# Optimization experiments

Measured on AMD Instinct MI355X. Metric: run time of the kernel, lower is better.

The kernel has to match this reference:

```python
"""Bidirectional hybrid encoder trunk: DEPTH pre-RMSNorm residual layers.

Each layer:
  xn = RMSNorm(x)
  [cq | ckv | k_rope | u | gate_logits] = xn @ W_in       (one combined input projection)
  branch A: multi-head latent attention (low-rank q / kv latents, decoupled shared rotary key,
            per-head QK RMS-norm, no mask) -> concat heads -> W_attn_up -> D_MODEL
  branch B: bidirectional S5 diagonal complex state-space layer (groups of 16 channels share a
            64-dim complex state, ZOH discretisation, associative scan forward and backward,
            y = Re(C_f s_f) + Re(C_b s_b) + D*u) -> GELU -> GLU to D_MODEL
  h = x + W_o( sigmoid(g_A) * A + sigmoid(g_B) * B )
  out = h + SwiGLU(RMSNorm(h))
Input  x: (BATCH, SEQ, D_MODEL) float32.  Output: (BATCH, SEQ, D_MODEL).
"""
import math
import jax
import jax.numpy as jnp
from jax import lax

D_MODEL = 1024
BATCH = 2
SEQ = 16384
DEPTH = 2

N_HEADS = 8
Q_LORA = 256
KV_LORA = 128
QK_NOPE = 64
QK_ROPE = 32
QK_DIM = QK_NOPE + QK_ROPE
V_DIM = 64
ATTN_WIDTH = N_HEADS * V_DIM
ROPE_THETA = 10000.0
Q_BLOCK = 128

D_SSM = 512
GROUP_CH = 16
N_GROUPS = D_SSM // GROUP_CH
STATE = 64
DT_MIN = 0.001
DT_MAX = 0.1

D_FF = ((8 * D_MODEL + 3 * 256 - 1) // (3 * 256)) * 256

IN_COLS = Q_LORA + KV_LORA + QK_ROPE + D_SSM + 2 * D_MODEL

EPS = 1e-6


def _rmsnorm(x, g):
    xf = x.astype(jnp.float32)
    y = xf * lax.rsqrt(jnp.mean(xf * xf, axis=-1, keepdims=True) + EPS)
    return (y * g.astype(jnp.float32)).astype(x.dtype)


def _rope(x, cos, sin):
    half = x.shape[-1] // 2
    x1, x2 = x[..., :half], x[..., half:]
    c = cos[None, :, None, :].astype(x.dtype)
    s = sin[None, :, None, :].astype(x.dtype)
    return jnp.concatenate([x1 * c - x2 * s, x2 * c + x1 * s], axis=-1)


def _mla(cq, ckv, k_rope, cos, sin, q_lat_g, w_uq, kv_lat_g, w_uk, w_uv, q_norm_g, k_norm_g):
    bsz, seq, _ = cq.shape
    cq = _rmsnorm(cq, q_lat_g)
    ckv = _rmsnorm(ckv, kv_lat_g)
    q = (cq @ w_uq).reshape(bsz, seq, N_HEADS, QK_DIM)
    k_nope = (ckv @ w_uk).reshape(bsz, seq, N_HEADS, QK_NOPE)
    v = (ckv @ w_uv).reshape(bsz, seq, N_HEADS, V_DIM)
    k_r = jnp.broadcast_to(k_rope[:, :, None, :], (bsz, seq, N_HEADS, QK_ROPE))
    k = jnp.concatenate([k_nope, k_r], axis=-1)
    q = _rmsnorm(q, q_norm_g)
    k = _rmsnorm(k, k_norm_g)
    q = jnp.concatenate([q[..., :QK_NOPE], _rope(q[..., QK_NOPE:], cos, sin)], axis=-1)
    k = jnp.concatenate([k[..., :QK_NOPE], _rope(k[..., QK_NOPE:], cos, sin)], axis=-1)
    scale = 1.0 / math.sqrt(QK_DIM)
    n_blk = seq // Q_BLOCK
    qb = q.reshape(bsz, n_blk, Q_BLOCK, N_HEADS, QK_DIM).transpose(1, 0, 2, 3, 4)

    def attend(qi):
        s = jnp.einsum('bqhd,bkhd->bhqk', qi, k, preferred_element_type=jnp.float32) * scale
        p = jax.nn.softmax(s, axis=-1)
        return jnp.einsum('bhqk,bkhv->bqhv', p.astype(v.dtype), v)

    o = lax.map(attend, qb)
    return o.transpose(1, 0, 2, 3, 4).reshape(bsz, seq, ATTN_WIDTH)


def _scan_combine(left, right):
    a1, b1 = left
    a2, b2 = right
    return a1 * a2, a2 * b1 + b2


def _s5_bidir(u, lam_re, lam_im, log_dt, b_re, b_im, c_re, c_im, d_skip):
    bsz, seq, _ = u.shape
    uf = u.astype(jnp.float32)
    ug = uf.reshape(bsz, seq, N_GROUPS, GROUP_CH).astype(jnp.complex64)
    y = d_skip.astype(jnp.float32) * uf
    for direction in range(2):
        lam = lax.complex(lam_re[direction].astype(jnp.float32), lam_im[direction].astype(jnp.float32))
        dt = jnp.exp(log_dt[direction].astype(jnp.float32))[:, None]
        lam_bar = jnp.exp(lam * dt)
        bmat = lax.complex(b_re[direction].astype(jnp.float32), b_im[direction].astype(jnp.float32))
        b_bar = ((lam_bar - 1.0) / lam)[..., None] * bmat
        bu = jnp.einsum('bsgc,gpc->bsgp', ug, b_bar)
        a = jnp.broadcast_to(lam_bar[None, None], (1, seq, N_GROUPS, STATE))
        _, states = lax.associative_scan(_scan_combine, (a, bu), reverse=(direction == 1), axis=1)
        cmat = lax.complex(c_re[direction].astype(jnp.float32), c_im[direction].astype(jnp.float32))
        y = y + jnp.real(jnp.einsum('bsgp,gcp->bsgc', states, cmat)).reshape(bsz, seq, D_SSM)
    return y.astype(u.dtype)


def _swiglu(x, w_gate, w_up, w_down):
    return (jax.nn.silu(x @ w_gate) * (x @ w_up)) @ w_down


def setup_inputs(seed: int = 0) -> dict:
    key = jax.random.key(seed)
    ks = jax.random.split(key, 32)

    def nrm(k, shape, fan_in):
        return jax.random.normal(k, shape, jnp.float32) * (fan_in ** -0.5)

    def gain(k, shape):
        return 1.0 + 0.02 * jax.random.normal(k, shape, jnp.float32)

    L = DEPTH
    n_idx = jnp.arange(STATE, dtype=jnp.float32)
    lam_re = -0.5 + 0.01 * jax.random.normal(ks[15], (L, 2, N_GROUPS, STATE), jnp.float32)
    lam_im = math.pi * n_idx + 0.01 * jax.random.normal(ks[16], (L, 2, N_GROUPS, STATE), jnp.float32)
    log_dt = jax.random.uniform(ks[17], (L, 2, N_GROUPS), jnp.float32,
                                minval=math.log(DT_MIN), maxval=math.log(DT_MAX))
    return {
        "x": jax.random.normal(ks[0], (BATCH, SEQ, D_MODEL), jnp.float32),
        "norm1_g": gain(ks[1], (L, D_MODEL)),
        "w_in": nrm(ks[2], (L, D_MODEL, IN_COLS), D_MODEL),
        "q_lat_g": gain(ks[3], (L, Q_LORA)),
        "w_uq": nrm(ks[4], (L, Q_LORA, N_HEADS * QK_DIM), Q_LORA),
        "kv_lat_g": gain(ks[5], (L, KV_LORA)),
        "w_uk": nrm(ks[6], (L, KV_LORA, N_HEADS * QK_NOPE), KV_LORA),
        "w_uv": nrm(ks[7], (L, KV_LORA, N_HEADS * V_DIM), KV_LORA),
        "q_norm_g": gain(ks[8], (L, QK_DIM)),
        "k_norm_g": gain(ks[9], (L, QK_DIM)),
        "w_attn_up": nrm(ks[10], (L, ATTN_WIDTH, D_MODEL), ATTN_WIDTH),
        "ssm_lam_re": lam_re,
        "ssm_lam_im": lam_im,
        "ssm_log_dt": log_dt,
        "ssm_b_re": nrm(ks[11], (L, 2, N_GROUPS, STATE, GROUP_CH), 2 * GROUP_CH),
        "ssm_b_im": nrm(ks[12], (L, 2, N_GROUPS, STATE, GROUP_CH), 2 * GROUP_CH),
        "ssm_c_re": nrm(ks[13], (L, 2, N_GROUPS, GROUP_CH, STATE), 2 * STATE),
        "ssm_c_im": nrm(ks[14], (L, 2, N_GROUPS, GROUP_CH, STATE), 2 * STATE),
        "ssm_d": jax.random.normal(ks[18], (L, D_SSM), jnp.float32),
        "w_glu": nrm(ks[19], (L, D_SSM, 2 * D_MODEL), D_SSM),
        "w_o": nrm(ks[20], (L, D_MODEL, D_MODEL), D_MODEL),
        "norm2_g": gain(ks[21], (L, D_MODEL)),
        "w_ffn_gate": nrm(ks[22], (L, D_MODEL, D_FF), D_MODEL),
        "w_ffn_up": nrm(ks[23], (L, D_MODEL, D_FF), D_MODEL),
        "w_ffn_down": nrm(ks[24], (L, D_FF, D_MODEL), D_FF),
    }


def reference(x, norm1_g, w_in, q_lat_g, w_uq, kv_lat_g, w_uk, w_uv, q_norm_g, k_norm_g,
              w_attn_up, ssm_lam_re, ssm_lam_im, ssm_log_dt, ssm_b_re, ssm_b_im, ssm_c_re,
              ssm_c_im, ssm_d, w_glu, w_o, norm2_g, w_ffn_gate, w_ffn_up, w_ffn_down):
    seq = x.shape[1]
    inv_freq = 1.0 / (ROPE_THETA ** (jnp.arange(0, QK_ROPE, 2, dtype=jnp.float32) / QK_ROPE))
    ang = jnp.arange(seq, dtype=jnp.float32)[:, None] * inv_freq[None, :]
    cos, sin = jnp.cos(ang), jnp.sin(ang)

    o1 = Q_LORA
    o2 = o1 + KV_LORA
    o3 = o2 + QK_ROPE
    o4 = o3 + D_SSM
    o5 = o4 + D_MODEL
    for l in range(DEPTH):
        xn = _rmsnorm(x, norm1_g[l])
        proj = xn @ w_in[l]
        cq, ckv, k_rope = proj[..., :o1], proj[..., o1:o2], proj[..., o2:o3]
        u = proj[..., o3:o4]
        gate_a = jax.nn.sigmoid(proj[..., o4:o5])
        gate_b = jax.nn.sigmoid(proj[..., o5:])

        attn = _mla(cq, ckv, k_rope, cos, sin, q_lat_g[l], w_uq[l], kv_lat_g[l], w_uk[l],
                    w_uv[l], q_norm_g[l], k_norm_g[l])
        branch_a = attn @ w_attn_up[l]

        y = _s5_bidir(u, ssm_lam_re[l], ssm_lam_im[l], ssm_log_dt[l], ssm_b_re[l], ssm_b_im[l],
                      ssm_c_re[l], ssm_c_im[l], ssm_d[l])
        z = jax.nn.gelu(y) @ w_glu[l]
        branch_b = z[..., :D_MODEL] * jax.nn.sigmoid(z[..., D_MODEL:])

        x = x + (gate_a * branch_a + gate_b * branch_b) @ w_o[l]
        x = x + _swiglu(_rmsnorm(x, norm2_g[l]), w_ffn_gate[l], w_ffn_up[l], w_ffn_down[l])
    return x
```

## Files before the change

kernel.hip:

```cpp
#include <hip/hip_runtime.h>
#include <hip/hip_cooperative_groups.h>
#include <cstdio>
#include <cstdint>
namespace cg = cooperative_groups;

#define LAS __attribute__((address_space(3)))
typedef unsigned short bf16_t;
typedef short bf16x8 __attribute__((ext_vector_type(8)));
typedef short s16x4 __attribute__((ext_vector_type(4)));
typedef float f32x4 __attribute__((ext_vector_type(4)));
typedef float f32x2 __attribute__((ext_vector_type(2)));
typedef float f32x16 __attribute__((ext_vector_type(16)));
typedef unsigned u32x4 __attribute__((ext_vector_type(4)));
typedef unsigned u32x2 __attribute__((ext_vector_type(2)));

constexpr int DM = 1024, BATCH = 2, SEQ = 16384, M = BATCH * SEQ, DEPTH = 2;
constexpr int NH = 8, QKD = 96, VD = 64;
constexpr int NG = 32, ST = 64;
constexpr int DFF = 2816;
constexpr int INC = 2976;
constexpr int PROJ_N = 3072;
constexpr int LDQ = 768, LDKV = 1280;
constexpr float EPS = 1e-6f;
constexpr int CHUNK = 512, NCH = SEQ / CHUNK;
// ... 51 lines not shown
        u.pm = fm + ((wgid % nig) % gsz); u.pn = (wgid % nig) / gsz; return true;
    }
};

typedef f32x4 Acc[2][2][4][2];

struct EpiBf {
    static constexpr bool PERM = true;
    bf16_t* O; int ldc; int sig_from;
    __device__ __forceinline__ void operator()(const Acc& acc, const Unit& u, int wr, int wc, int fr, int fq) const {
        const int row0 = u.pm * BM + wr * 64 + fr, col0 = u.pn * BM + wc * 32 + 8 * fq; const bool sg = u.pn >= sig_from;
#pragma unroll
        for (int ai = 0; ai < 2; ++ai)
#pragma unroll
            for (int m = 0; m < 4; ++m) { bf16_t* rowp = O + (size_t)(row0 + ai * HALF + m * 16) * ldc + col0;
#pragma unroll
                for (int bj = 0; bj < 2; ++bj) { f32x4 v0 = acc[ai][bj][m][0], v1 = acc[ai][bj][m][1];
                    if (sg) {
#pragma unroll
                        for (int i = 0; i < 4; ++i) { v0[i] = sigm(v0[i]); v1[i] = sigm(v1[i]); } }
                    u32x4 w; w.x = cvt_pk_bf16(v0[0], v0[1]); w.y = cvt_pk_bf16(v0[2], v0[3]); w.z = cvt_pk_bf16(v1[0], v1[1]); w.w = cvt_pk_bf16(v1[2], v1[3]);
                    *(u32x4*)(rowp + bj * HALF) = w; }
                asm volatile("" ::: "memory"); }
    }
};
template <int MODE> struct EpiPair {
    static constexpr bool PERM = true;
    bf16_t* O; int ldc; const bf16_t* gate; int ldg, goff;
    __device__ __forceinline__ void operator()(const Acc& acc, const Unit& u, int wr, int wc, int fr, int fq) const {
        const int row0 = u.pm * BM + wr * 64 + fr, j00 = u.pn * 128 + wc * 16 + 4 * fq;
#pragma unroll
        for (int ai = 0; ai < 2; ++ai)
#pragma unroll
            for (int m = 0; m < 4; ++m) { const size_t row = (size_t)(row0 + ai * HALF + m * 16);
#pragma unroll
                for (int bj = 0; bj < 2; ++bj) { const int j0 = j00 + bj * 64; const f32x4 a = acc[ai][bj][m][0], b = acc[ai][bj][m][1]; float o[4];
                    if (MODE == 0) { const u32x2 gw = *(const u32x2*)(gate + row * ldg + goff + j0);
                        const float g0 = bf_lo(gw.x), g1 = bf_hi(gw.x), g2 = bf_lo(gw.y), g3 = bf_hi(gw.y);
                        o[0] = g0 * a[0] * sigm(b[0]); o[1] = g1 * a[1] * sigm(b[1]); o[2] = g2 * a[2] * sigm(b[2]); o[3] = g3 * a[3] * sigm(b[3]);
                    } else {
#pragma unroll
                        for (int i = 0; i < 4; ++i) o[i] = a[i] * sigm(a[i]) * b[i]; }
                    u32x2 w; w.x = cvt_pk_bf16(o[0], o[1]); w.y = cvt_pk_bf16(o[2], o[3]);
                    *(u32x2*)(O + row * ldc + j0) = w; }
                asm volatile("" ::: "memory"); }
    }
};
struct EpiGateAcc {
    static constexpr bool PERM = true;
    bf16_t* O; int ldc; const bf16_t* gate; int ldg, goff;
    __device__ __forceinline__ void operator()(const Acc& acc, const Unit& u, int wr, int wc, int fr, int fq) const {
        const int row0 = u.pm * BM + wr * 64 + fr, col0 = u.pn * BM + wc * 32 + 8 * fq;
#pragma unroll
        for (int ai = 0; ai < 2; ++ai) {
            u32x4 gw[4][2], mw[4][2];
#pragma unroll
            for (int m = 0; m < 4; ++m) { const size_t row = (size_t)(row0 + ai * HALF + m * 16);
#pragma unroll
                for (int bj = 0; bj < 2; ++bj) { const int col = col0 + bj * HALF; gw[m][bj] = *(const u32x4*)(gate + row * ldg + goff + col); mw[m][bj] = *(const u32x4*)(O + row * ldc + col); } }
#pragma unroll
            for (int m = 0; m < 4; ++m) { const size_t row = (size_t)(row0 + ai * HALF + m * 16);
#pragma unroll
                for (int bj = 0; bj < 2; ++bj) { const int col = col0 + bj * HALF; const f32x4 v0 = acc[ai][bj][m][0], v1 = acc[ai][bj][m][1];
                    const u32x4 g_ = gw[m][bj], m_ = mw[m][bj]; u32x4 w;
                    w.x = cvt_pk_bf16(bf_lo(g_.x) * v0[0] + bf_lo(m_.x), bf_hi(g_.x) * v0[1] + bf_hi(m_.x));
                    w.y = cvt_pk_bf16(bf_lo(g_.y) * v0[2] + bf_lo(m_.y), bf_hi(g_.y) * v0[3] + bf_hi(m_.y));
                    w.z = cvt_pk_bf16(bf_lo(g_.z) * v1[0] + bf_lo(m_.z), bf_hi(g_.z) * v1[1] + bf_hi(m_.z));
                    w.w = cvt_pk_bf16(bf_lo(g_.w) * v1[2] + bf_lo(m_.w), bf_hi(g_.w) * v1[3] + bf_hi(m_.w));
                    *(u32x4*)(O + row * ldc + col) = w; } }
            asm volatile("" ::: "memory"); }
    }
};
struct EpiRes {
    static constexpr bool PERM = false;
    const float* base; float* out;
    __device__ __forceinline__ void operator()(const Acc& acc, const Unit& u, int wr, int wc, int fr, int fq) const {
        const int row0 = u.pm * BM + wr * 64 + fr, col0 = u.pn * BM + wc * 32 + 4 * fq;
#pragma unroll
        for (int ai = 0; ai < 2; ++ai) {
            f32x4 bs[4][2][2];
#pragma unroll
            for (int m = 0; m < 4; ++m) { const size_t off = (size_t)(row0 + ai * HALF + m * 16) * DM + col0;
#pragma unroll
                for (int bj = 0; bj < 2; ++bj)
#pragma unroll
                    for (int n = 0; n < 2; ++n) bs[m][bj][n] = *(const f32x4*)(base + off + bj * HALF + n * 16); }
#pragma unroll
            for (int m = 0; m < 4; ++m) { const size_t off = (size_t)(row0 + ai * HALF + m * 16) * DM + col0;
#pragma unroll
                for (int bj = 0; bj < 2; ++bj)
#pragma unroll
                    for (int n = 0; n < 2; ++n) *(f32x4*)(out + off + bj * HALF + n * 16) = bs[m][bj][n] + acc[ai][bj][m][n]; }
            asm volatile("" ::: "memory"); }
    }
};

template <class Epi>
__device__ __forceinline__ void gemm_phase(LAS unsigned char* lds, const Gemm g, const StaticOrder& S, const Epi& E) {
    int tid = threadIdx.x; asm volatile("" : "+v"(tid));
    const int wid = __builtin_amdgcn_readfirstlane(tid >> 6), lane = tid & 63, wr = wid >> 2, wc = wid & 3, fr = lane & 15, fq = lane >> 4;
    const int K = g.K, nt = K / BK, lda = g.lda;
    unsigned voffA[2], voffB[2];
#pragma unroll
    for (int i = 0; i < 2; ++i) { int R, C; stage_rc(tid * 16 + i * 8192, R, C); const int Rb = Epi::PERM ? ((R & ~31) + perm32(R & 31)) : R;
        voffA[i] = (unsigned)(R * lda + C) * 2u; voffB[i] = (unsigned)(Rb * K + C) * 2u; }
    const size_t kstep = (size_t)(BK * 2);
    const size_t hA = (size_t)HALF * lda * 2, hB = (size_t)HALF * K * 2;
    const size_t tA = 2 * hA, tB = 2 * hB;
    const unsigned ldsw = (unsigned)wid * 1024u;
    const int aoff = lds_byte(wr * 64 + fr, fq * 8), boff = lds_byte(wc * 32 + fr, fq * 8);
#define PG8_SA(b, h) (((b) * 2 + (h)) * HTB)
#define PG8_SB(b, h) ((4 + (b) * 2 + (h)) * HTB)
#define PG8_STAGE(bufoff, gbase, voff) do { _Pragma("unroll") for (int _i = 0; _i < 2; ++_i) \
        __builtin_amdgcn_global_load_lds((const unsigned*)((const char*)(gbase) + (voff)[_i]), (LAS unsigned*)(lds + (bufoff) + ldsw + _i * 8192), 16, 0, 0); } while (0)
#define PG8_LDA(dst, b, h) do { _Pragma("unroll") for (int m = 0; m < 4; ++m) _Pragma("unroll") for (int k = 0; k < 2; ++k) dst[m][k] = *(const LAS bf16x8*)(lds + PG8_SA(b, h) + aoff + m * 2048 + k * 1024); } while (0)
#define PG8_LDB(dst, b, h) do { _Pragma("unroll") for (int n = 0; n < 2; ++n) _Pragma("unroll") for (int k = 0; k < 2; ++k) dst[n][k] = *(const LAS bf16x8*)(lds + PG8_SB(b, h) + boff + n * 2048 + k * 1024); } while (0)
#define PG8_MMA(ai, bj, At, Bt) do { __builtin_amdgcn_s_setprio(1); _Pragma("unroll") for (int m = 0; m < 4; ++m) _Pragma("unroll") for (int n = 0; n < 2; ++n) _Pragma("unroll") for (int k = 0; k < 2; ++k) \
        acc[ai][bj][m][n] = __builtin_amdgcn_mfma_f32_16x16x32_bf16(Bt[n][k], At[m][k], acc[ai][bj][m][n], 0, 0, 0); __builtin_amdgcn_s_setprio(0); } while (0)
#define PG8_WAIT_V(n) asm volatile("s_waitcnt vmcnt(" #n ")" ::: "memory")
#define PG8_WAIT_L(n) asm volatile("s_waitcnt lgkmcnt(" #n ")" ::: "memory")
#define PG8_BAR __builtin_amdgcn_s_barrier()
#define PG8_SCHED __builtin_amdgcn_sched_barrier(0)
    Unit cur, nxt; int ui = 0;
    if (!S.next(0, cur)) return;
    Acc acc;
#pragma unroll
    for (int a = 0; a < 2; ++a)
#pragma unroll
        for (int b = 0; b < 2; ++b)
#pragma unroll
            for (int m = 0; m < 4; ++m)
#pragma unroll
                for (int n = 0; n < 2; ++n) acc[a][b][m][n] = (f32x4){0.f, 0.f, 0.f, 0.f};
    bf16x8 At[4][2], B0[2][2], B1[2][2];
    const char* cA = (const char*)g.A + (size_t)cur.pm * tA; const char* cB = (const char*)g.Bt + (size_t)cur.pn * tB;
    PG8_STAGE(PG8_SB(0, 0), cB, voffB); PG8_STAGE(PG8_SB(0, 1), cB + hB, voffB); PG8_STAGE(PG8_SA(0, 0), cA, voffA); PG8_STAGE(PG8_SA(0, 1), cA + hA, voffA);
    if (wr == 1) PG8_BAR;
    PG8_WAIT_V(2); PG8_BAR;
    PG8_STAGE(PG8_SB(1, 0), cB + kstep, voffB); PG8_STAGE(PG8_SA(1, 0), cA + kstep, voffA); PG8_STAGE(PG8_SB(1, 1), cB + hB + kstep, voffB);
    PG8_WAIT_V(6); PG8_BAR;
    for (;;) {
        const bool has_next = S.next(ui + 1, nxt);
        const char* nA = has_next ? (const char*)g.A + (size_t)nxt.pm * tA : cA; const char* nB = has_next ? (const char*)g.Bt + (size_t)nxt.pn * tB : cB;
        for (int t = 0; t < nt; t += 2) {
            const bool last = (t == nt - 2);
            const char* a1 = cA + (size_t)(t + 1) * kstep;
// ... 131 lines not shown
    const int kst0 = KSWZ(kr0, kcc0 * 16), kst1 = KSWZ(kr1, kcc1 * 16), vst = v_st(vr, vc);
    const int vb0 = (int)(uintptr_t)V_lds + v_rd_base(lane);
    struct { bf16x8 v, k0, k1; } sr_[2];
#define SLOAD(i, kk0) do { sr_[i].v = *reinterpret_cast<const bf16x8*>(&Vh[(long)((kk0) + vr) * LDKV + vc]); \
    sr_[i].k0 = *reinterpret_cast<const bf16x8*>(&Kh[(long)((kk0) + kr0) * LDKV + kcc0 * 8]); \
    sr_[i].k1 = *reinterpret_cast<const bf16x8*>(&Kh[(long)((kk0) + kr1) * LDKV + kcc1 * 8]); } while (0)
#define SWRITE(b, i) do { *(bf16x8*)(V_lds + (b) * SHM_V + vst) = sr_[i].v; \
    *(bf16x8*)(K_lds + (b) * SHM_K + kst0) = sr_[i].k0; \
    if (k1ok) *(bf16x8*)(K_lds + (b) * SHM_K + kst1) = sr_[i].k1; } while (0)
#define SWAIT() asm volatile("s_waitcnt vmcnt(3)" ::: "memory")
#define RESC(a) do { if (__any((a) < 1.f)) { if (hi == 0) al_l[r32] = (a); asm volatile("s_waitcnt lgkmcnt(0)" ::: "memory"); \
    _Pragma("unroll") for (int d = 0; d < 2; ++d) _Pragma("unroll") for (int r = 0; r < 16; ++r) o[d][r] *= al_l[crow(r, hi)]; } } while (0)
    f32x16 pA0, pA1, pB0, pB1; float alA, alB; bf16x8 pa0, pa1, pa2, pa3; const int NT = seq / KVBLK;
    constexpr int SE = 0, SO = 1;
    SLOAD(SE, 0); asm volatile("s_waitcnt vmcnt(0)" ::: "memory"); SWRITE(0, SE); __syncthreads();
    qkt(pA0, pA1, K_lds, qr, negm, r32, hi); partialSM(pA0, pA1, mhat, negm, alA);
    SLOAD(SO, KVBLK); SLOAD(SE, 2 * KVBLK);
    SWAIT(); SWRITE(1, SO); __syncthreads();
    for (int j = 1; j + 1 < NT; j += 2) {
        SBAR(); qkt(pB0, pB1, K_lds + SHM_K, qr, negm, r32, hi);
        finishSM(pA0, pA1, alA, l_reg, pa0, pa1, pa2, pa3); SBAR();
        SLOAD(SO, (j + 2) * KVBLK); SBAR();
        pv_d0(o, vb0, pa0, pa1, pa2, pa3); partialSM(pB0, pB1, mhat, negm, alB);
        __syncthreads(); SWAIT(); SWRITE(0, SE);
        RESC(alB); __syncthreads();
        SBAR(); qkt(pA0, pA1, K_lds, qr, negm, r32, hi);
        finishSM(pB0, pB1, alB, l_reg, pa0, pa1, pa2, pa3); SBAR();
        { const int jn = (j + 3 < NT) ? (j + 3) : (NT - 1); SLOAD(SE, jn * KVBLK); } SBAR();
        pv_d0(o, vb0 + (int)SHM_V, pa0, pa1, pa2, pa3); partialSM(pA0, pA1, mhat, negm, alA);
        __syncthreads(); SWAIT(); SWRITE(1, SO);
        RESC(alA); __syncthreads();
    }
    SBAR(); qkt(pB0, pB1, K_lds + SHM_K, qr, negm, r32, hi);
    finishSM(pA0, pA1, alA, l_reg, pa0, pa1, pa2, pa3); SBAR();
    pv_d0(o, vb0, pa0, pa1, pa2, pa3); partialSM(pB0, pB1, mhat, negm, alB);
    __syncthreads(); RESC(alB);
    finishSM(pB0, pB1, alB, l_reg, pa0, pa1, pa2, pa3); SBAR();
    pv_d0(o, vb0 + (int)SHM_V, pa0, pa1, pa2, pa3);
    if (hi == 0) li_l[r32] = l_reg; asm volatile("s_waitcnt lgkmcnt(0)" ::: "memory");
    float rli[16];
#pragma unroll
    for (int r = 0; r < 16; ++r) rli[r] = __builtin_amdgcn_rcpf(li_l[crow(r, hi)]);
    bf16_t* Ow = Ob + (long)(wid * QBLK) * LDQ;
#pragma unroll
    for (int r = 0; r < 16; ++r) { int orow = crow(r, hi);
#pragma unroll
        for (int d0 = 0; d0 < 2; ++d0) Ow[(long)orow * LDQ + d0 * 32 + r32] = f2bf(o[d0][r] * rli[r]); }
#undef SLOAD
#undef SWRITE
#undef SWAIT
#undef RESC
}

__device__ __forceinline__ void partialSM_abs(f32x16& p0, f32x16& p1, float& mhat, float& alpha) {
    float pmax = p0[0], pmb = p1[0];
#pragma unroll
    for (int r = 1; r < 16; ++r) { pmax = fmaxf(pmax, p0[r]); pmb = fmaxf(pmb, p1[r]); }
    pmax = fmaxf(pmax, pmb);
    { auto rr = __builtin_amdgcn_permlane32_swap(__float_as_uint(pmax), __float_as_uint(pmax), false, false);
      pmax = fmaxf(__uint_as_float(rr[0]), __uint_as_float(rr[1])); }
    alpha = 1.f;
    if (__builtin_expect(!__all((pmax - mhat <= THRL) && (mhat == 0.f)), 0)) {
        const float rel = pmax - mhat;
        if (rel > THRL) { mhat += rel; alpha = __builtin_amdgcn_exp2f(-rel); }
#pragma unroll
        for (int r = 0; r < 16; ++r) { p0[r] -= mhat; p1[r] -= mhat; }
    }
#pragma unroll
    for (int r = 0; r < 16; ++r) p0[r] = __builtin_amdgcn_exp2f(p0[r]);
}
constexpr int PP_LDS = 3 * (int)SHM_K + 3 * (int)SHM_V + 8 * 64 * 4;
__device__ __forceinline__ void attn_pp(const bf16_t* Qb, const bf16_t* __restrict__ Kh, const bf16_t* __restrict__ Vh, bf16_t* Ob, const int ldo, int seq, char* lds) {
    int tid = threadIdx.x; asm volatile("" : "+v"(tid));
    const int wid = tid >> 6, lane = tid & 63, r32 = lane & 31, hi = lane >> 5;
    const int half = __builtin_amdgcn_readfirstlane(wid >> 2);
    char* K_lds = lds; char* V_lds = lds + 3 * SHM_K;
    float* ws = (float*)(lds + 3 * SHM_K + 3 * SHM_V) + wid * 64; float* li_l = ws; float* al_l = ws + 32;
    float mhat = 0.f, l_reg = 0; f32x16 o[2] = {}; bf16x8 qr[6];
    const bf16_t* Qw = Qb + (long)(wid * QBLK + r32) * LDQ + hi * 8;
#pragma unroll
    for (int d0 = 0; d0 < 6; ++d0) qr[d0] = *reinterpret_cast<const bf16x8*>(Qw + d0 * 16);
    const int kc0 = tid, kc1 = (tid < 256) ? 512 + tid : tid;
    const int kr0 = kc0 / 12, kcc0 = kc0 % 12, kr1 = kc1 / 12, kcc1 = kc1 % 12;
    const bool k1ok = tid < 256;
    const int vr = tid >> 3, vc = (tid & 7) * 8;
    const int kst0 = KSWZ(kr0, kcc0 * 16), kst1 = KSWZ(kr1, kcc1 * 16), vst = v_st(vr, vc);
    const int vb0 = (int)(uintptr_t)V_lds + v_rd_base(lane);
    bf16x8 gk0, gk1, gv;
    bf16x8 kf[12];
    s16x4 vl[2][4], vh[2][4];
#define KREAD(slot) do { const char* Ks_ = K_lds + (slot) * (int)SHM_K; _Pragma("unroll") for (int d0 = 0; d0 < 6; ++d0) { const int cb = (d0 * 16 + hi * 8) * 2; \
    kf[2 * d0] = *reinterpret_cast<const bf16x8*>(Ks_ + KSWZ(r32, cb)); kf[2 * d0 + 1] = *reinterpret_cast<const bf16x8*>(Ks_ + KSWZ(32 + r32, cb)); } } while (0)
#define VISSUE0(vb_) do { const int vb__ = (vb_); \
    vl[0][0] = tr_read<v_rd_off(0, 0, 0)>(vb__); vh[0][0] = tr_read<v_rd_off(0, 0, 1)>(vb__); vl[0][1] = tr_read<v_rd_off(0, 1, 0)>(vb__); vh[0][1] = tr_read<v_rd_off(0, 1, 1)>(vb__); \
    vl[0][2] = tr_read<v_rd_off(0, 2, 0)>(vb__); vh[0][2] = tr_read<v_rd_off(0, 2, 1)>(vb__); vl[0][3] = tr_read<v_rd_off(0, 3, 0)>(vb__); vh[0][3] = tr_read<v_rd_off(0, 3, 1)>(vb__); } while (0)
#define VISSUE1(vb_) do { const int vb__ = (vb_); \
    vl[1][0] = tr_read<v_rd_off(1, 0, 0)>(vb__); vh[1][0] = tr_read<v_rd_off(1, 0, 1)>(vb__); vl[1][1] = tr_read<v_rd_off(1, 1, 0)>(vb__); vh[1][1] = tr_read<v_rd_off(1, 1, 1)>(vb__); \
    vl[1][2] = tr_read<v_rd_off(1, 2, 0)>(vb__); vh[1][2] = tr_read<v_rd_off(1, 2, 1)>(vb__); vl[1][3] = tr_read<v_rd_off(1, 3, 0)>(vb__); vh[1][3] = tr_read<v_rd_off(1, 3, 1)>(vb__); } while (0)
#define VPK(d, k) (bf16x8){vl[d][k][0], vl[d][k][1], vl[d][k][2], vl[d][k][3], vh[d][k][0], vh[d][k][1], vh[d][k][2], vh[d][k][3]}
#define PVMMA0() do { asm volatile("s_waitcnt lgkmcnt(8)" ::: "memory"); SBAR(); \
    o[0] = __builtin_amdgcn_mfma_f32_32x32x16_bf16(pa0, VPK(0, 0), o[0], 0, 0, 0); o[0] = __builtin_amdgcn_mfma_f32_32x32x16_bf16(pa1, VPK(0, 1), o[0], 0, 0, 0); \
    o[0] = __builtin_amdgcn_mfma_f32_32x32x16_bf16(pa2, VPK(0, 2), o[0], 0, 0, 0); o[0] = __builtin_amdgcn_mfma_f32_32x32x16_bf16(pa3, VPK(0, 3), o[0], 0, 0, 0); SBAR(); } while (0)
#define PVMMA1() do { asm volatile("s_waitcnt lgkmcnt(0)" ::: "memory"); SBAR(); \
    o[1] = __builtin_amdgcn_mfma_f32_32x32x16_bf16(pa0, VPK(1, 0), o[1], 0, 0, 0); o[1] = __builtin_amdgcn_mfma_f32_32x32x16_bf16(pa1, VPK(1, 1), o[1], 0, 0, 0); \
    o[1] = __builtin_amdgcn_mfma_f32_32x32x16_bf16(pa2, VPK(1, 2), o[1], 0, 0, 0); o[1] = __builtin_amdgcn_mfma_f32_32x32x16_bf16(pa3, VPK(1, 3), o[1], 0, 0, 0); } while (0)
#define QKREG(D0A, D0B) do { _Pragma("unroll") for (int d0 = (D0A); d0 < (D0B); ++d0) { p0 = __builtin_amdgcn_mfma_f32_32x32x16_bf16(kf[2 * d0], qr[d0], p0, 0, 0, 0); p1 = __builtin_amdgcn_mfma_f32_32x32x16_bf16(kf[2 * d0 + 1], qr[d0], p1, 0, 0, 0); } } while (0)
#define LOADK(kk0) do { gk0 = *reinterpret_cast<const bf16x8*>(&Kh[(long)((kk0) + kr0) * LDKV + kcc0 * 8]); gk1 = *reinterpret_cast<const bf16x8*>(&Kh[(long)((kk0) + kr1) * LDKV + kcc1 * 8]); } while (0)
#define LOADV(kk0) do { gv = *reinterpret_cast<const bf16x8*>(&Vh[(long)((kk0) + vr) * LDKV + vc]); } while (0)
#define WRITEK(slot) do { *(bf16x8*)(K_lds + (slot) * (int)SHM_K + kst0) = gk0; if (k1ok) *(bf16x8*)(K_lds + (slot) * (int)SHM_K + kst1) = gk1; } while (0)
#define WRITEV(slot) do { *(bf16x8*)(V_lds + (slot) * (int)SHM_V + vst) = gv; } while (0)
#define BARRIER() do { asm volatile("s_waitcnt lgkmcnt(0)" ::: "memory"); __builtin_amdgcn_s_barrier(); asm volatile("" ::: "memory"); SBAR(); } while (0)
#define RESC(a) do { if (__any((a) < 1.f)) { if (hi == 0) al_l[r32] = (a); asm volatile("s_waitcnt lgkmcnt(0)" ::: "memory"); \
    _Pragma("unroll") for (int d = 0; d < 2; ++d) _Pragma("unroll") for (int r = 0; r < 16; ++r) o[d][r] *= al_l[crow(r, hi)]; } } while (0)
    const int NT = seq / KVBLK;
    LOADK(0); asm volatile("s_waitcnt vmcnt(0)" ::: "memory"); WRITEK(0);
    LOADK(KVBLK); asm volatile("s_waitcnt vmcnt(0)" ::: "memory"); WRITEK(1);
    BARRIER();
    KREAD(0);
    LOADK(2 * KVBLK); LOADV(0);
    if (half == 1) BARRIER();
    f32x16 p0, p1; float alpha; bf16x8 pa0, pa1, pa2, pa3;
    int s0 = 0, s1 = 1, s2 = 2;
    for (int i = 0; i < NT; ++i) {
        if (i > 0) VISSUE0(vb0 + s2 * (int)SHM_V);
        SBAR();
        p0 = f32x16{}; p1 = f32x16{};
        QKREG(0, 3);
        SBAR();
        if (i > 0) VISSUE1(vb0 + s2 * (int)SHM_V);
        SBAR();
        QKREG(3, 6);
        SBAR();
        if (i > 0) { PVMMA0(); PVMMA1(); }
        asm volatile("s_waitcnt vmcnt(0)" ::: "memory");
        WRITEK(s2); WRITEV(s0);
        BARRIER();
        if (i + 1 < NT) KREAD(s1);
        { const int tk = (i + 3 < NT) ? i + 3 : NT - 1, tv = (i + 1 < NT) ? i + 1 : NT - 1; LOADK(tk * KVBLK); LOADV(tv * KVBLK); }
        partialSM_abs(p0, p1, mhat, alpha);
        finishSM(p0, p1, alpha, l_reg, pa0, pa1, pa2, pa3);
        RESC(alpha);
        BARRIER();
        { const int t = s0; s0 = s1; s1 = s2; s2 = t; }
    }
    VISSUE0(vb0 + s2 * (int)SHM_V); VISSUE1(vb0 + s2 * (int)SHM_V); PVMMA0(); PVMMA1();
    BARRIER();
    if (half == 0) BARRIER();
    if (hi == 0) li_l[r32] = l_reg; asm volatile("s_waitcnt lgkmcnt(0)" ::: "memory");
    float rli[16];
#pragma unroll
    for (int r = 0; r < 16; ++r) rli[r] = __builtin_amdgcn_rcpf(li_l[crow(r, hi)]);
    bf16_t* Ow = Ob + (long)(wid * QBLK) * ldo;
#pragma unroll
    for (int r = 0; r < 16; ++r) { int orow = crow(r, hi);
#pragma unroll
        for (int d0 = 0; d0 < 2; ++d0) Ow[(long)orow * ldo + d0 * 32 + r32] = f2bf(o[d0][r] * rli[r]); }
#undef KREAD
#undef VISSUE0
#undef VISSUE1
#undef VPK
#undef PVMMA0
#undef PVMMA1
#undef QKREG
#undef LOADK
#undef LOADV
#undef WRITEK
#undef WRITEV
#undef BARRIER
#undef RESC
}
#undef KSWZ
#undef SBAR
}

__device__ __forceinline__ float wsrc(const Args& a, int mat, int l, int k, int n) {
    switch (mat) {
    case 0: { const int s = (n < 416) ? n : ((n < 512) ? -1 : n - 96);
              return s < 0 ? 0.f : a.in[2][((size_t)l * DM + k) * INC + s] * a.in[1][l * DM + k]; }
    case 1: return a.in[4][((size_t)l * 256 + k) * 768 + n] * a.in[3][l * 256 + k];
    case 2: { const float g = a.in[5][l * 128 + k];
              if (n < 768) { const int h = n / 96, j = n % 96; return j < 64 ? a.in[6][((size_t)l * 128 + k) * 512 + h * 64 + j] * g : 0.f; }
              return a.in[7][((size_t)l * 128 + k) * 512 + (n - 768)] * g; }
    case 3: return a.in[10][((size_t)l * 512 + k) * 1024 + n];
    case 4: { const int s = ((n >> 2) & 1) * 1024 + (n >> 3) * 4 + (n & 3); return a.in[19][((size_t)l * 512 + k) * 2048 + s]; }
    case 5: return a.in[20][((size_t)l * 1024 + k) * 1024 + n];
    case 6: { const int j = (n >> 3) * 4 + (n & 3); const float* w = ((n >> 2) & 1) ? a.in[23] : a.in[22];
              return w[((size_t)l * 1024 + k) * DFF + j] * a.in[21][l * 1024 + k]; }
    default: return a.in[24][((size_t)l * DFF + k) * 1024 + n];
    }
}
__device__ __forceinline__ void transpose_item(const Args& a, int mat, int l, int Kd, int Nd, bf16_t* WT, LAS float* scr, int item, int lane) {
    const int nblk = Nd / 32, kb = item / nblk, nb = item % nblk, k0 = 64 * kb, n0 = 32 * nb;
    float tv[32];
#pragma unroll
// ... 448 lines not shown
            bf16_t* Qb = Q + ((size_t)b * SEQ + (size_t)qb * 256) * LDQ + h * QKD;
            bf16_t* Ob = DUM + ((size_t)b * SEQ + (size_t)qb * 256) * LDQ + h * QKD;
            const bf16_t* Kh = KV + (size_t)b * SEQ * LDKV + h * QKD;
            const bf16_t* Vh = KV + (size_t)b * SEQ * LDKV + 768 + h * VD;
            att::attn_body(Qb, Kh, Vh, Ob, SEQ, (char*)lds);
          }
          cg::this_grid().sync(); }
#endif
        for (int u = vcu; u < BATCH * NH * (SEQ / 256); u += G) {
            const int bh = u / (SEQ / 256), qb = u % (SEQ / 256), b = bh / NH, h = bh % NH;
            __syncthreads();
            bf16_t* Qb = Q + ((size_t)b * SEQ + (size_t)qb * 256) * LDQ + h * QKD;
            const bf16_t* Kh = KV + (size_t)b * SEQ * LDKV + h * QKD;
            const bf16_t* Vh = KV + (size_t)b * SEQ * LDKV + 768 + h * VD;
            bf16_t* Ob = (bf16_t*)(ws + WS_ATT) + ((size_t)b * SEQ + (size_t)qb * 256) * 512 + h * VD;
            att::attn_pp(Qb, Kh, Vh, Ob, 512, SEQ, (char*)lds);
        }
        __syncthreads();
        { int t2 = threadIdx.x; asm volatile("" : "+v"(t2)); const int lane2 = t2 & 63, wave2 = __builtin_amdgcn_readfirstlane(t2 >> 6);
        for (int rep = 0; rep < 1 + PROBE_S5; ++rep)
        for (int it = gw; it < BATCH * NG * NCH; it += NGW) s5_item<true>(a, l, it, lane2, ldsl + wave2 * S5_LDS_WAVE); }
    } else if constexpr (SP == 5) {
        pg8::Gemm g{(const bf16_t*)(ws + WS_YG), (const bf16_t*)((const char*)WL + W4), M, 2048, 512, 512};
        pg8::StaticOrder S; S.init(M, 2048, G, bx);
        pg8::EpiPair<0> E{(bf16_t*)(ws + WS_MIX), DM, PROJ, PROJ_N, 2048};
        for (int rep_ = 0; rep_ < GEMM_REP(E); ++rep_) pg8::gemm_phase(ldsl, g, S, E);
    } else if constexpr (SP == 6) {
        pg8::Gemm g{(const bf16_t*)(ws + WS_ATT), (const bf16_t*)((const char*)WL + W3), M, 1024, 512, 512};
        pg8::StaticOrder S; S.init(M, 1024, G, bx);
        pg8::EpiGateAcc E{(bf16_t*)(ws + WS_MIX), DM, PROJ, PROJ_N, 1024};
        for (int rep_ = 0; rep_ < GEMM_REP(E); ++rep_) pg8::gemm_phase(ldsl, g, S, E);
    } else if constexpr (SP == 7) {
        pg8::Gemm g{(const bf16_t*)(ws + WS_MIX), (const bf16_t*)((const char*)WL + W5), M, 1024, 1024, DM};
        pg8::StaticOrder S; S.init(M, 1024, G, bx);
        pg8::EpiRes E{xin, (float*)(ws + WS_H)};
        for (int rep_ = 0; rep_ < GEMM_REP(E); ++rep_) pg8::gemm_phase(ldsl, g, S, E);
    } else if constexpr (SP == 8) {
        const float* H = (const float*)(ws + WS_H); bf16_t* HN = (bf16_t*)(ws + WS_HN);
        for (int m = gw; m < M; m += 2 * NGW) { const int m2 = (m + NGW < M) ? m + NGW : m; norm_row2(H + (size_t)m * DM, HN + (size_t)m * DM, H + (size_t)m2 * DM, HN + (size_t)m2 * DM, lane); }
    } else if constexpr (SP == 9) {
        pg8::Gemm g{(const bf16_t*)(ws + WS_HN), (const bf16_t*)((const char*)WL + W6), M, 2 * DFF, 1024, DM};
        pg8::StaticOrder S; S.init(M, 2 * DFF, G, bx);
        pg8::EpiPair<1> E{PROJ, DFF, nullptr, 0, 0};
        for (int rep_ = 0; rep_ < GEMM_REP(E); ++rep_) pg8::gemm_phase(ldsl, g, S, E);
    } else {
        pg8::Gemm g{PROJ, (const bf16_t*)((const char*)WL + W7), M, 1024, DFF, DFF};
        pg8::StaticOrder S; S.init(M, 1024, G, bx);
        pg8::EpiRes E{(const float*)(ws + WS_H), a.out};
        for (int rep_ = 0; rep_ < GEMM_REP(E); ++rep_) pg8::gemm_phase(ldsl, g, S, E);
    }
}


__global__ void __launch_bounds__(512, 2) mega_fwd(Args a) {
    __builtin_assume(__builtin_amdgcn_workitem_id_y() == 0); __builtin_assume(__builtin_amdgcn_workitem_id_z() == 0);
    extern __shared__ __attribute__((aligned(16))) unsigned char lds[];
    cg::grid_group grid = cg::this_grid();
    const int tid = threadIdx.x, lane = tid & 63, wave = __builtin_amdgcn_readfirstlane(tid >> 6);
    const int G = gridDim.x, bx = blockIdx.x;
    const int vcu = (G % 8 == 0) ? (bx % 8) * (G / 8) + bx / 8 : bx;
    const int gw = vcu * 8 + wave, NGW = G * 8;
    LAS unsigned char* ldsl = (LAS unsigned char*)lds;
    unsigned char* ws = a.ws;


    const int lo = a.ph_lo, hi = a.ph_hi;
    unsigned* barw = (unsigned*)a.ws;
    volatile LAS unsigned* bst = (volatile LAS unsigned*)(ldsl + 131072);
    if (tid < 2) bst[tid] = 0u;
    if (bx == 0) { for (int i = tid; i < XCD_BAR_WORDS; i += 512) __hip_atomic_store(barw + i, 0u, __ATOMIC_RELAXED, __HIP_MEMORY_SCOPE_AGENT); }
    __syncthreads();
#define IN(k) (lo <= (k) && (k) < hi)
    if (IN(0)) p0_prologue(a, ldsl, gw, NGW, wave, lane);
    grid.sync();
    const XcdBarrier xbar = xcd_barrier_post(barw, bst);
#define SEAM(k) do { if ((k) + 1 < hi) xcd_barrier(xbar); } while (0)
#define LAYER(l) \
    if (IN(1 + (l) * NPH_LAYER + 0))  { layer_phase<0>(a, (l), ldsl, lds, G, bx, vcu, gw, NGW, lane);  SEAM(1 + (l) * NPH_LAYER + 0); } \
    if (IN(1 + (l) * NPH_LAYER + 1))  { layer_phase<1>(a, (l), ldsl, lds, G, bx, vcu, gw, NGW, lane);  SEAM(1 + (l) * NPH_LAYER + 1); } \
    if (IN(1 + (l) * NPH_LAYER + 2))  { layer_phase<2>(a, (l), ldsl, lds, G, bx, vcu, gw, NGW, lane);  SEAM(1 + (l) * NPH_LAYER + 2); } \
    if (IN(1 + (l) * NPH_LAYER + 3))  { layer_phase<3>(a, (l), ldsl, lds, G, bx, vcu, gw, NGW, lane);  SEAM(1 + (l) * NPH_LAYER + 3); } \
    if (IN(1 + (l) * NPH_LAYER + 4))  { layer_phase<4>(a, (l), ldsl, lds, G, bx, vcu, gw, NGW, lane);  SEAM(1 + (l) * NPH_LAYER + 4); } \
    if (IN(1 + (l) * NPH_LAYER + 5))  { layer_phase<5>(a, (l), ldsl, lds, G, bx, vcu, gw, NGW, lane);  SEAM(1 + (l) * NPH_LAYER + 5); } \
    if (IN(1 + (l) * NPH_LAYER + 6))  { layer_phase<6>(a, (l), ldsl, lds, G, bx, vcu, gw, NGW, lane);  SEAM(1 + (l) * NPH_LAYER + 6); } \
    if (IN(1 + (l) * NPH_LAYER + 7))  { layer_phase<7>(a, (l), ldsl, lds, G, bx, vcu, gw, NGW, lane);  SEAM(1 + (l) * NPH_LAYER + 7); } \
    if (IN(1 + (l) * NPH_LAYER + 8))  { layer_phase<8>(a, (l), ldsl, lds, G, bx, vcu, gw, NGW, lane);  SEAM(1 + (l) * NPH_LAYER + 8); } \
    if (IN(1 + (l) * NPH_LAYER + 9))  { layer_phase<9>(a, (l), ldsl, lds, G, bx, vcu, gw, NGW, lane);  SEAM(1 + (l) * NPH_LAYER + 9); } \
    if (IN(1 + (l) * NPH_LAYER + 10)) { layer_phase<10>(a, (l), ldsl, lds, G, bx, vcu, gw, NGW, lane); SEAM(1 + (l) * NPH_LAYER + 10); }
    LAYER(0)
    LAYER(1)
#undef LAYER
#undef IN
#undef SEAM
}

extern "C" void kernel_launch(void* const* d_in, const int* in_sizes, int n_in, void* d_out, int out_size, void* d_ws, size_t ws_size, hipStream_t stream) {
    static int grid = 0;
    if (grid == 0) {
        if (n_in != 25 || in_sizes[0] != M * DM || out_size != M * DM || ws_size < WS_END) {
            fprintf(stderr, "kernel_launch: shape/workspace mismatch (n_in %d, in0 %d, out %d, ws %zu, need %zu); nothing launched\n", n_in, n_in > 0 ? in_sizes[0] : -1, out_size, ws_size, (size_t)WS_END);
            grid = -1; return; }
        int dev = 0, cus = 0, per_cu = 0;
        if (hipGetDevice(&dev) != hipSuccess || hipDeviceGetAttribute(&cus, hipDeviceAttributeMultiprocessorCount, dev) != hipSuccess) { grid = -1; return; }
        if (hipFuncSetAttribute((const void*)mega_fwd, hipFuncAttributeMaxDynamicSharedMemorySize, LDS_BYTES) != hipSuccess) { fprintf(stderr, "kernel_launch: hipFuncSetAttribute failed\n"); grid = -1; return; }
        if (hipOccupancyMaxActiveBlocksPerMultiprocessor(&per_cu, (const void*)mega_fwd, 512, LDS_BYTES) != hipSuccess || per_cu < 1) {
            fprintf(stderr, "kernel_launch: occupancy query reports %d blocks per CU\n", per_cu); per_cu = 1; }
        (void)hipGetLastError();
// ... 11 lines not shown
```

Baseline: 6.282 ms.

## Drop two-blocks-per-CU bound, stream epilogue loads, skip rescale on fast path

Removes the min-blocks-per-CU=2 launch bound so the compiler may use more registers per thread. The gate/accumulate and residual epilogues now load and store inside one loop instead of batching all loads into register arrays first, which lowers register pressure. In the attention loop, the rescale of the output accumulator is skipped when the softmax max stayed under the fixed threshold, avoiding multiplies by alpha=1. The fast-path test now compares pmax itself to the threshold, not pmax minus mhat; that is equivalent only because mhat is also required to be zero. Removing the bound may cut occupancy to one block per CU, and it can change how many blocks the cooperative grid can hold.

```diff
diff --git a/kernel.hip b/kernel.hip
--- a/kernel.hip
+++ b/kernel.hip
@@ -127,23 +127,19 @@
     __device__ __forceinline__ void operator()(const Acc& acc, const Unit& u, int wr, int wc, int fr, int fq) const {
         const int row0 = u.pm * BM + wr * 64 + fr, col0 = u.pn * BM + wc * 32 + 8 * fq;
 #pragma unroll
-        for (int ai = 0; ai < 2; ++ai) {
-            u32x4 gw[4][2], mw[4][2];
+        for (int ai = 0; ai < 2; ++ai)
 #pragma unroll
             for (int m = 0; m < 4; ++m) { const size_t row = (size_t)(row0 + ai * HALF + m * 16);
 #pragma unroll
-                for (int bj = 0; bj < 2; ++bj) { const int col = col0 + bj * HALF; gw[m][bj] = *(const u32x4*)(gate + row * ldg + goff + col); mw[m][bj] = *(const u32x4*)(O + row * ldc + col); } }
-#pragma unroll
-            for (int m = 0; m < 4; ++m) { const size_t row = (size_t)(row0 + ai * HALF + m * 16);
-#pragma unroll
                 for (int bj = 0; bj < 2; ++bj) { const int col = col0 + bj * HALF; const f32x4 v0 = acc[ai][bj][m][0], v1 = acc[ai][bj][m][1];
-                    const u32x4 g_ = gw[m][bj], m_ = mw[m][bj]; u32x4 w;
-                    w.x = cvt_pk_bf16(bf_lo(g_.x) * v0[0] + bf_lo(m_.x), bf_hi(g_.x) * v0[1] + bf_hi(m_.x));
-                    w.y = cvt_pk_bf16(bf_lo(g_.y) * v0[2] + bf_lo(m_.y), bf_hi(g_.y) * v0[3] + bf_hi(m_.y));
-                    w.z = cvt_pk_bf16(bf_lo(g_.z) * v1[0] + bf_lo(m_.z), bf_hi(g_.z) * v1[1] + bf_hi(m_.z));
-                    w.w = cvt_pk_bf16(bf_lo(g_.w) * v1[2] + bf_lo(m_.w), bf_hi(g_.w) * v1[3] + bf_hi(m_.w));
-                    *(u32x4*)(O + row * ldc + col) = w; } }
-            asm volatile("" ::: "memory"); }
+                    const u32x4 gw = *(const u32x4*)(gate + row * ldg + goff + col); const u32x4 mw = *(const u32x4*)(O + row * ldc + col);
+                    u32x4 w;
+                    w.x = cvt_pk_bf16(bf_lo(gw.x) * v0[0] + bf_lo(mw.x), bf_hi(gw.x) * v0[1] + bf_hi(mw.x));
+                    w.y = cvt_pk_bf16(bf_lo(gw.y) * v0[2] + bf_lo(mw.y), bf_hi(gw.y) * v0[3] + bf_hi(mw.y));
+                    w.z = cvt_pk_bf16(bf_lo(gw.z) * v1[0] + bf_lo(mw.z), bf_hi(gw.z) * v1[1] + bf_hi(mw.z));
+                    w.w = cvt_pk_bf16(bf_lo(gw.w) * v1[2] + bf_lo(mw.w), bf_hi(gw.w) * v1[3] + bf_hi(mw.w));
+                    *(u32x4*)(O + row * ldc + col) = w; }
+                asm volatile("" ::: "memory"); }
     }
 };
 struct EpiRes {
@@ -152,21 +148,15 @@
     __device__ __forceinline__ void operator()(const Acc& acc, const Unit& u, int wr, int wc, int fr, int fq) const {
         const int row0 = u.pm * BM + wr * 64 + fr, col0 = u.pn * BM + wc * 32 + 4 * fq;
 #pragma unroll
-        for (int ai = 0; ai < 2; ++ai) {
-            f32x4 bs[4][2][2];
+        for (int ai = 0; ai < 2; ++ai)
 #pragma unroll
             for (int m = 0; m < 4; ++m) { const size_t off = (size_t)(row0 + ai * HALF + m * 16) * DM + col0;
 #pragma unroll
                 for (int bj = 0; bj < 2; ++bj)
 #pragma unroll
-                    for (int n = 0; n < 2; ++n) bs[m][bj][n] = *(const f32x4*)(base + off + bj * HALF + n * 16); }
-#pragma unroll
-            for (int m = 0; m < 4; ++m) { const size_t off = (size_t)(row0 + ai * HALF + m * 16) * DM + col0;
-#pragma unroll
-                for (int bj = 0; bj < 2; ++bj)
-#pragma unroll
-                    for (int n = 0; n < 2; ++n) *(f32x4*)(out + off + bj * HALF + n * 16) = bs[m][bj][n] + acc[ai][bj][m][n]; }
-            asm volatile("" ::: "memory"); }
+                    for (int n = 0; n < 2; ++n) { const f32x4 bs = *(const f32x4*)(base + off + bj * HALF + n * 16);
+                        *(f32x4*)(out + off + bj * HALF + n * 16) = bs + acc[ai][bj][m][n]; }
+                asm volatile("" ::: "memory"); }
     }
 };
 
@@ -404,7 +394,7 @@
 #undef RESC
 }
 
-__device__ __forceinline__ void partialSM_abs(f32x16& p0, f32x16& p1, float& mhat, float& alpha) {
+__device__ __forceinline__ bool partialSM_abs(f32x16& p0, f32x16& p1, float& mhat, float& alpha) {
     float pmax = p0[0], pmb = p1[0];
 #pragma unroll
     for (int r = 1; r < 16; ++r) { pmax = fmaxf(pmax, p0[r]); pmb = fmaxf(pmb, p1[r]); }
@@ -412,7 +402,8 @@
     { auto rr = __builtin_amdgcn_permlane32_swap(__float_as_uint(pmax), __float_as_uint(pmax), false, false);
       pmax = fmaxf(__uint_as_float(rr[0]), __uint_as_float(rr[1])); }
     alpha = 1.f;
-    if (__builtin_expect(!__all((pmax - mhat <= THRL) && (mhat == 0.f)), 0)) {
+    const bool slow = !__all((pmax <= THRL) && (mhat == 0.f));
+    if (__builtin_expect(slow, 0)) {
         const float rel = pmax - mhat;
         if (rel > THRL) { mhat += rel; alpha = __builtin_amdgcn_exp2f(-rel); }
 #pragma unroll
@@ -420,6 +411,7 @@
     }
 #pragma unroll
     for (int r = 0; r < 16; ++r) p0[r] = __builtin_amdgcn_exp2f(p0[r]);
+    return slow;
 }
 constexpr int PP_LDS = 3 * (int)SHM_K + 3 * (int)SHM_V + 8 * 64 * 4;
 __device__ __forceinline__ void attn_pp(const bf16_t* Qb, const bf16_t* __restrict__ Kh, const bf16_t* __restrict__ Vh, bf16_t* Ob, const int ldo, int seq, char* lds) {
@@ -489,9 +481,9 @@
         BARRIER();
         if (i + 1 < NT) KREAD(s1);
         { const int tk = (i + 3 < NT) ? i + 3 : NT - 1, tv = (i + 1 < NT) ? i + 1 : NT - 1; LOADK(tk * KVBLK); LOADV(tv * KVBLK); }
-        partialSM_abs(p0, p1, mhat, alpha);
+        const bool slow_ = partialSM_abs(p0, p1, mhat, alpha);
         finishSM(p0, p1, alpha, l_reg, pa0, pa1, pa2, pa3);
-        RESC(alpha);
+        if (slow_) RESC(alpha);
         BARRIER();
         { const int t = s0; s0 = s1; s1 = s2; s2 = t; }
     }
@@ -1046,7 +1038,7 @@
 }
 
 
-__global__ void __launch_bounds__(512, 2) mega_fwd(Args a) {
+__global__ void __launch_bounds__(512) mega_fwd(Args a) {
     __builtin_assume(__builtin_amdgcn_workitem_id_y() == 0); __builtin_assume(__builtin_amdgcn_workitem_id_z() == 0);
     extern __shared__ __attribute__((aligned(16))) unsigned char lds[];
     cg::grid_group grid = cg::this_grid();
```

New measurement: 6.256 ms. Within noise of the previous version (-0.4%).
